# Kernel tuning notes

Measured on AMD Instinct MI355X. Metric: run time of the kernel, lower is better.

Reference implementation:

```python
import jax, jax.numpy as jnp
from jax import lax

D_MODEL = 1024
BATCH = 2
SEQ = 8192
DEPTH = 4
DEC_BATCH = 128
DEC_SEQ = 8
PAST_LEN = 8192

N_A_LAYERS = DEPTH // 2
N_B_LAYERS = DEPTH - N_A_LAYERS
CHUNK = 128
D_SGU = 2 * D_MODEL
SGU_GROUPS = 8
SGU_GROUP_DIM = D_SGU // SGU_GROUPS
HEAD_DIM = 64
N_HEADS = D_MODEL // HEAD_DIM
N_KV_HEADS = max(1, N_HEADS // 8)
GROUP = N_HEADS // N_KV_HEADS
WINDOW = 128
PEER_HEADS = 8
N_KEYS = 128
N_EXPERTS = N_KEYS * N_KEYS
D_KEY = 256
PEER_TOPK = 16
PEER_BLOCK = 256
D_PLE = 256
DEEPNORM_ALPHA = (2.0 * DEPTH) ** 0.25
DEEPNORM_BETA = (8.0 * DEPTH) ** -0.25
LN_EPS = 1e-5


def layer_norm(x, g, b):
    xf = x.astype(jnp.float32)
    mu = jnp.mean(xf, -1, keepdims=True)
    var = jnp.mean(jnp.square(xf - mu), -1, keepdims=True)
    y = (xf - mu) * lax.rsqrt(var + LN_EPS)
    return (y * g.astype(jnp.float32) + b.astype(jnp.float32)).astype(x.dtype)


def alibi_slopes():
    s = [2.0 ** (-8.0 * (h + 1) / N_HEADS) for h in range(N_HEADS)]
    return jnp.asarray(s, jnp.float32).reshape(N_KV_HEADS, GROUP)


def sgu_mixer(x, w_in, b_in, ln_g, ln_b, w_s, b_s, w_out, b_out):
    bsz, L, _ = x.shape
    z = jax.nn.gelu(x @ w_in + b_in)
    u, v = jnp.split(z, 2, axis=-1)
    v = layer_norm(v, ln_g, ln_b)
    c = min(L, CHUNK)
    n = L // c
    mask = jnp.tril(jnp.ones((c, c), bool))
    ws = jnp.where(mask, w_s[:, :c, :c], 0.0)
    vc = v.reshape(bsz, n, c, SGU_GROUPS, SGU_GROUP_DIM)
    mixed = jnp.einsum('gts,bnsgc->bntgc', ws, vc) + b_s[:, :c].T[None, None, :, :, None]
    gated = u * mixed.reshape(bsz, L, D_SGU)
    return gated @ w_out + b_out, v


def shared_kv(h, w_kv):
    bsz, L, _ = h.shape
    kv = (h @ w_kv).reshape(bsz, L, 2, N_KV_HEADS, HEAD_DIM)
    return kv[:, :, 0], kv[:, :, 1]


def sink_softmax(s, mask, sinks):
    s = jnp.where(mask, s, -jnp.inf)
    sink = sinks.astype(jnp.float32)[:, :, None, None]
    m = jnp.maximum(jnp.max(s, -1, keepdims=True), sink)
    p = jnp.exp(s - m)
    return p / (jnp.sum(p, -1, keepdims=True) + jnp.exp(sink - m))


def window_attn_prompt(x, k, v, w_q, sinks, w_o, slopes):
    bsz, S, _ = x.shape
    nb = S // WINDOW
    q = (x @ w_q).reshape(bsz, nb, WINDOW, N_KV_HEADS, GROUP, HEAD_DIM)
    kb = k.reshape(bsz, nb, WINDOW, N_KV_HEADS, HEAD_DIM)
    vb = v.reshape(bsz, nb, WINDOW, N_KV_HEADS, HEAD_DIM)
    pad = ((0, 0), (1, 0), (0, 0), (0, 0), (0, 0))
    kk = jnp.concatenate([jnp.pad(kb, pad)[:, :-1], kb], axis=2)
    vv = jnp.concatenate([jnp.pad(vb, pad)[:, :-1], vb], axis=2)
    s = jnp.einsum('bnqkgd,bnskd->bnkgqs', q, kk).astype(jnp.float32) * (HEAD_DIM ** -0.5)
    qi = jnp.arange(WINDOW)[:, None] + WINDOW
    kj = jnp.arange(2 * WINDOW)[None, :]
    dist = qi - kj
    blk = jnp.arange(nb)[:, None, None]
    valid = (dist >= 0) & (dist < WINDOW) & ((blk > 0) | (kj >= WINDOW))
    s = s - slopes[:, :, None, None] * dist.astype(jnp.float32)
    p = sink_softmax(s, valid[None, :, None, None], sinks)
    o = jnp.einsum('bnkgqs,bnskd->bnqkgd', p.astype(vv.dtype), vv)
    return o.reshape(bsz, S, N_HEADS * HEAD_DIM) @ w_o


def window_attn_sample(x, k_all, v_all, w_q, sinks, w_o, slopes):
    bsz, L, _ = x.shape
    wc = k_all.shape[1] - L
    q = (x @ w_q).reshape(bsz, L, N_KV_HEADS, GROUP, HEAD_DIM)
    s = jnp.einsum('bqkgd,bskd->bkgqs', q, k_all).astype(jnp.float32) * (HEAD_DIM ** -0.5)
    dist = (jnp.arange(L)[:, None] + wc) - jnp.arange(wc + L)[None, :]
    valid = (dist >= 0) & (dist < WINDOW)
    s = s - slopes[:, :, None, None] * dist.astype(jnp.float32)
    p = sink_softmax(s, valid, sinks)
    o = jnp.einsum('bkgqs,bskd->bqkgd', p.astype(v_all.dtype), v_all)
    return o.reshape(bsz, L, N_HEADS * HEAD_DIM) @ w_o


def peer(x, w_q, subkeys, u_tab, v_tab):
    shp = x.shape
    xt = x.reshape(-1, D_MODEL)
    T = xt.shape[0]
    blk = min(PEER_BLOCK, T)
    Tp = -(-T // blk) * blk
    xb = jnp.pad(xt, ((0, Tp - T), (0, 0))).reshape(Tp // blk, blk, D_MODEL)

    def one_block(xs):
        q = (xs @ w_q).reshape(blk, PEER_HEADS, 2, D_KEY // 2)
        s = jnp.einsum('thpc,pnc->thpn', q, subkeys).astype(jnp.float32)
        s1, i1 = lax.top_k(s[:, :, 0], PEER_TOPK)
        s2, i2 = lax.top_k(s[:, :, 1], PEER_TOPK)
        cand = (s1[..., :, None] + s2[..., None, :]).reshape(blk, PEER_HEADS, PEER_TOPK * PEER_TOPK)
        cidx = (i1[..., :, None] * N_KEYS + i2[..., None, :]).reshape(blk, PEER_HEADS, PEER_TOPK * PEER_TOPK)
        top_s, pos = lax.top_k(cand, PEER_TOPK)
        eidx = jnp.take_along_axis(cidx, pos, -1).reshape(blk, PEER_HEADS * PEER_TOPK)
        g = jax.nn.softmax(top_s, -1).reshape(blk, PEER_HEADS * PEER_TOPK)
        act = jax.nn.gelu(jnp.einsum('ted,td->te', u_tab[eidx], xs))
        return jnp.einsum('te,ted->td', g.astype(act.dtype) * act, v_tab[eidx])

    y = lax.map(one_block, xb)
    return y.reshape(Tp, D_MODEL)[:T].reshape(shp)


def setup_inputs(seed: int = 0) -> dict:
    key = jax.random.key(seed)
    ks = iter(jax.random.split(key, 48))

    def nrm(shape, scale):
        return jax.random.normal(next(ks), shape, jnp.float32) * scale

    wc = min(WINDOW, PAST_LEN)
    kvd = N_KV_HEADS * HEAD_DIM
    return {
        "x_prompt": nrm((BATCH, SEQ, D_MODEL), 1.0),
        "x_sample": nrm((DEC_BATCH, DEC_SEQ, D_MODEL), 1.0),
        "cache_k_win": nrm((DEC_BATCH, wc, N_KV_HEADS, HEAD_DIM), 1.0),
        "cache_v_win": nrm((DEC_BATCH, wc, N_KV_HEADS, HEAD_DIM), 1.0),
        "p_prompt": nrm((DEPTH, BATCH, SEQ, D_PLE), 1.0),
        "p_sample": nrm((DEPTH, DEC_BATCH, DEC_SEQ, D_PLE), 1.0),
        "ln1_g": 1.0 + nrm((DEPTH, D_MODEL), 0.02),
        "ln1_b": nrm((DEPTH, D_MODEL), 0.02),
        "ln2_g": 1.0 + nrm((DEPTH, D_MODEL), 0.02),
        "ln2_b": nrm((DEPTH, D_MODEL), 0.02),
        "sgu_w_in": nrm((N_A_LAYERS, D_MODEL, 2 * D_SGU), D_MODEL ** -0.5),
        "sgu_b_in": nrm((N_A_LAYERS, 2 * D_SGU), 0.02),
        "sgu_ln_g": 1.0 + nrm((N_A_LAYERS, D_SGU), 0.02),
        "sgu_ln_b": nrm((N_A_LAYERS, D_SGU), 0.02),
        "sgu_w_s": nrm((N_A_LAYERS, SGU_GROUPS, CHUNK, CHUNK), 0.5 * CHUNK ** -0.5),
        "sgu_b_s": 1.0 + nrm((N_A_LAYERS, SGU_GROUPS, CHUNK), 0.02),
        "sgu_w_out": nrm((N_A_LAYERS, D_SGU, D_MODEL), DEEPNORM_BETA * D_SGU ** -0.5),
        "sgu_b_out": nrm((N_A_LAYERS, D_MODEL), 0.02),
        "attn_w_kv": nrm((D_MODEL, 2 * kvd), D_MODEL ** -0.5),
        "attn_w_q": nrm((N_B_LAYERS, D_MODEL, N_HEADS * HEAD_DIM), D_MODEL ** -0.5),
        "attn_sinks": nrm((N_B_LAYERS, N_HEADS), 0.5),
        "attn_w_o": nrm((N_B_LAYERS, N_HEADS * HEAD_DIM, D_MODEL), DEEPNORM_BETA * (N_HEADS * HEAD_DIM) ** -0.5),
        "peer_w_q": nrm((DEPTH, D_MODEL, PEER_HEADS * D_KEY), D_MODEL ** -0.5),
        "peer_subkeys": nrm((DEPTH, 2, N_KEYS, D_KEY // 2), (D_KEY // 2) ** -0.5),
        "peer_u": nrm((DEPTH, N_EXPERTS, D_MODEL), D_MODEL ** -0.5),
        "peer_v": nrm((DEPTH, N_EXPERTS, D_MODEL), DEEPNORM_BETA * PEER_HEADS ** -0.5),
        "ple_w": nrm((DEPTH, D_PLE, D_MODEL), D_PLE ** -0.5),
        "ple_gate_w": nrm((DEPTH, D_MODEL, D_MODEL), D_MODEL ** -0.5),
        "ple_gate_b": nrm((DEPTH, D_MODEL), 0.02),
    }


def reference(x_prompt, x_sample, cache_k_win, cache_v_win, p_prompt, p_sample,
              ln1_g, ln1_b, ln2_g, ln2_b,
              sgu_w_in, sgu_b_in, sgu_ln_g, sgu_ln_b, sgu_w_s, sgu_b_s, sgu_w_out, sgu_b_out,
              attn_w_kv, attn_w_q, attn_sinks, attn_w_o,
              peer_w_q, peer_subkeys, peer_u, peer_v,
              ple_w, ple_gate_w, ple_gate_b):
    slopes = alibi_slopes()

    def channel_and_ple(h, p, i):
        h = layer_norm(DEEPNORM_ALPHA * h + peer(h, peer_w_q[i], peer_subkeys[i], peer_u[i], peer_v[i]),
                       ln2_g[i], ln2_b[i])
        gate = jax.nn.sigmoid(h @ ple_gate_w[i] + ple_gate_b[i])
        return h + gate * (p @ ple_w[i])

    hp, hs = x_prompt, x_sample
    sgu_rows = []
    kp = vp = k_all = v_all = None
    for i in range(DEPTH):
        if i < N_A_LAYERS:
            a_args = (sgu_w_in[i], sgu_b_in[i], sgu_ln_g[i], sgu_ln_b[i],
                      sgu_w_s[i], sgu_b_s[i], sgu_w_out[i], sgu_b_out[i])
            mp, _ = sgu_mixer(hp, *a_args)
            ms, v_rows = sgu_mixer(hs, *a_args)
            sgu_rows.append(v_rows)
        else:
            if i == N_A_LAYERS:
                kp, vp = shared_kv(hp, attn_w_kv)
                kn, vn = shared_kv(hs, attn_w_kv)
                k_all = jnp.concatenate([cache_k_win.astype(kn.dtype), kn], axis=1)
                v_all = jnp.concatenate([cache_v_win.astype(vn.dtype), vn], axis=1)
            j = i - N_A_LAYERS
            sinks = attn_sinks[j].reshape(N_KV_HEADS, GROUP)
            mp = window_attn_prompt(hp, kp, vp, attn_w_q[j], sinks, attn_w_o[j], slopes)
            ms = window_attn_sample(hs, k_all, v_all, attn_w_q[j], sinks, attn_w_o[j], slopes)
        hp = layer_norm(DEEPNORM_ALPHA * hp + mp, ln1_g[i], ln1_b[i])
        hs = layer_norm(DEEPNORM_ALPHA * hs + ms, ln1_g[i], ln1_b[i])
        hp = channel_and_ple(hp, p_prompt[i], i)
        hs = channel_and_ple(hs, p_sample[i], i)

    wc = cache_k_win.shape[1]
    new_k_win_prompt = kp[:, -WINDOW:]
    new_v_win_prompt = vp[:, -WINDOW:]
    new_k_win_sample = k_all[:, -wc:]
    new_v_win_sample = v_all[:, -wc:]
    new_sgu_v_sample = jnp.stack(sgu_rows, axis=0)
    return (hp, hs, new_k_win_prompt, new_v_win_prompt, new_k_win_sample, new_v_win_sample, new_sgu_v_sample)
```

## Files before the change

### kernel.hip

```cpp
#include <hip/hip_runtime.h>
#include <cstdio>
#include <cstdint>
namespace pg8 {
#define PG8_LAS __attribute__((address_space(3)))
typedef unsigned short bf16_t;
typedef short bf16x8 __attribute__((ext_vector_type(8)));
typedef float f32x4 __attribute__((ext_vector_type(4)));
typedef unsigned u32x4 __attribute__((ext_vector_type(4)));
constexpr int BM = 256, BK = 64, HALF = 128, HTB = HALF * BK * 2  , STAGE_BYTES = 8 * HTB, NXCD = 8, WGM = 8;

__host__ __device__ __forceinline__ int lds_byte(int r, int c) { const int st = (r >> 4) * 2 + (c >> 5), rr = r & 15, cc = c & 31, ob = rr * 64 + cc * 2; return st * 1024 + (ob ^ (((ob >> 9) & 1) << 5)); }
__host__ __device__ __forceinline__ void stage_rc(int b, int& R, int& C) { const int st = b / 1024, sb = b % 1024, swz = sb ^ (((sb >> 9) & 1) << 5); R = (st >> 1) * 16 + swz / 64; C = (st & 1) * 32 + (swz % 64) / 2; }
__host__ __device__ __forceinline__ int perm32(int rho) { const int n = rho >> 4, i = rho & 15; return 8 * (i >> 2) + 4 * n + (i & 3); }

struct Unit { int pm, pn, pb; };
struct Gemm { const bf16_t* A; const bf16_t* Bt; int M, N, K; };

struct StaticOrder {
    int nM, nN, nwg, G, c, mper;
    __host__ __device__ void init(int M, int N, int G_, int c_, int mper_ = 1 << 28) { nM = M / BM; nN = N / BM; nwg = nM * nN; G = G_; c = c_; mper = mper_; }
    __host__ __device__ bool next(int i, Unit& u) const {
        const long L = (long)i * G + c; if (L >= nwg) return false;
        int wgid = (int)L; { const int q = nwg / NXCD, r = nwg % NXCD, xcd = wgid % NXCD, off = wgid / NXCD; wgid = (xcd < r ? xcd * (q + 1) : r * (q + 1) + (xcd - r) * q) + off; }
        const int nig = WGM * nN, gid = wgid / nig, fm = gid * WGM, gsz = (nM - fm) < WGM ? (nM - fm) : WGM;
// ... 512 lines not shown
            }
        }
    }
};

struct EpiQKV {
    static constexpr bool PERM = true, AFTER_DRAIN = false;
    bf16* qb; bf16* kvb; float* out;
    __device__ __forceinline__ void apply4(int row, int col, f32x4 a) const {
        v2u w; w.x = pk2(a[0], a[1]); w.y = pk2(a[2], a[3]); *(v2u*)(qb + (size_t)row * D + col) = w;
    }
    __device__ __forceinline__ void operator()(AccRef acc, const Unit& u, int wr, int wc, int fr, int fq) const {
        asm volatile("" : "+v"(fr), "+v"(fq));
        const int row0 = u.pm * 256 + wr * 64 + fr, cl = wc * 32 + 8 * fq;
        const bool iskv = u.pn >= 4;
#pragma unroll
        for (int ai = 0; ai < 2; ++ai)
#pragma unroll
            for (int m = 0; m < 4; ++m) {
                const int row = row0 + ai * 128 + m * 16;
#pragma unroll
                for (int bj = 0; bj < 2; ++bj) {
                    const f32x4 v0 = acc[ai][bj][m][0], v1 = acc[ai][bj][m][1];
                    v4u w; w.x = pk2(v0[0], v0[1]); w.y = pk2(v0[2], v0[3]); w.z = pk2(v1[0], v1[1]); w.w = pk2(v1[2], v1[3]);
                    const int c = cl + bj * 128;
                    if (!iskv) { *(v4u*)(qb + (size_t)row * D + u.pn * 256 + c) = w; }
                    else {
                        *(v4u*)(kvb + (size_t)row * 256 + c) = w;
                        long widx = -1;
                        size_t base = 0;
                        if (row < TP) { const int s = row & 8191; if (s >= 8064) { widx = (long)(row >> 13) * 128 + (s - 8064); base = (bj == 0) ? O_KP : O_VP; } }
                        else { const int r = row - TP; widx = (long)(r >> 3) * 128 + 120 + (r & 7); base = (bj == 0) ? O_KS : O_VS; }
                        if (widx >= 0) { float* o = out + base + (size_t)widx * 128 + cl; *(f32x4*)o = v0; *(f32x4*)(o + 4) = v1; }
                    }
                }
            }
    }
};

template <class Epi>
__device__ __forceinline__ void sgemm64(Frame& F, const bf16* A, const bf16* Bt, int row_base, int nrt, int nct, int K, const Epi& E) {
    constexpr int PS = 68;
    LAS float* part = (LAS float*)F.lds;
    const int lane = F.lane, fr = lane & 15, fq = lane >> 4, wk = F.wave & 3, wm = F.wave >> 2, kper = K / 4;
    for (int tile = F.bx; tile < nrt * nct; tile += F.G) {
        const int rt = tile / nct, ct = tile % nct, r0 = row_base + rt * 64, c0 = ct * 64;
        f32x4 acc[2][4];
#pragma unroll
        for (int mt = 0; mt < 2; ++mt)
#pragma unroll
            for (int nt = 0; nt < 4; ++nt) acc[mt][nt] = (f32x4){0.f, 0.f, 0.f, 0.f};
        const bf16* Ap = A + (size_t)(r0 + wm * 32 + fr) * K + wk * kper + fq * 8;
        const bf16* Bp = Bt + (size_t)(c0 + fr) * K + wk * kper + fq * 8;
#pragma unroll 4
        for (int ks = 0; ks < kper / 32; ++ks) {
            bf16x8 af[2], bfr[4];
#pragma unroll
            for (int mt = 0; mt < 2; ++mt) af[mt] = *(const bf16x8*)(Ap + (size_t)mt * 16 * K + ks * 32);
#pragma unroll
            for (int nt = 0; nt < 4; ++nt) bfr[nt] = *(const bf16x8*)(Bp + (size_t)nt * 16 * K + ks * 32);
#pragma unroll
            for (int mt = 0; mt < 2; ++mt)
#pragma unroll
                for (int nt = 0; nt < 4; ++nt) acc[mt][nt] = __builtin_amdgcn_mfma_f32_16x16x32_bf16(bfr[nt], af[mt], acc[mt][nt], 0, 0, 0);
        }
#pragma unroll
        for (int mt = 0; mt < 2; ++mt)
#pragma unroll
            for (int nt = 0; nt < 4; ++nt) *(LAS f32x4*)(part + (size_t)((wk * 64 + wm * 32 + mt * 16 + fr) * PS + nt * 16 + 4 * fq)) = acc[mt][nt];
        __syncthreads();
        {
            const int row = F.tid >> 3, cg = (F.tid & 7) * 8;
            f32x4 s0 = (f32x4){0.f, 0.f, 0.f, 0.f}, s1 = (f32x4){0.f, 0.f, 0.f, 0.f};
#pragma unroll
            for (int w = 0; w < 4; ++w) { s0 += *(const LAS f32x4*)(part + (size_t)((w * 64 + row) * PS + cg)); s1 += *(const LAS f32x4*)(part + (size_t)((w * 64 + row) * PS + cg + 4)); }
            E.apply4(r0 + row, c0 + cg, s0); E.apply4(r0 + row, c0 + cg + 4, s1);
        }
        __syncthreads();
    }
}

__device__ __forceinline__ void p0_transpose_item(const float* W, int K, int N, bf16* WT, int row_off, LAS float* scr, int item, int lane) {
    const int nblk = N / 32, kb = item / nblk, nb = item % nblk, k0 = 64 * kb, n0 = 32 * nb;
    float tv[32];
#pragma unroll
    for (int i = 0; i < 32; ++i) { const int kk = 2 * i + (lane >> 5); tv[i] = W[(size_t)(k0 + kk) * N + n0 + (lane & 31)]; }
#pragma unroll
    for (int i = 0; i < 32; ++i) { const int kk = 2 * i + (lane >> 5); scr[kk * 33 + (lane & 31)] = tv[i]; }
    LDS_WAIT(); asm volatile("" ::: "memory");
    const int c = lane & 7;
#pragma unroll
    for (int j = 0; j < 4; ++j) { const int n = (lane >> 3) + 8 * j; const LAS float* s = scr + (8 * c) * 33 + n;
        v4u o; o.x = pk2(s[0 * 33], s[1 * 33]); o.y = pk2(s[2 * 33], s[3 * 33]); o.z = pk2(s[4 * 33], s[5 * 33]); o.w = pk2(s[6 * 33], s[7 * 33]);
        *(v4u*)(WT + (size_t)(row_off + n0 + n) * K + k0 + 8 * c) = o; }
    LDS_WAIT(); asm volatile("" ::: "memory");
}
__device__ __forceinline__ void p0_cvt(const float* src, bf16* dst, size_t n8, size_t gt, size_t ngt) {
    for (size_t i = gt; i < n8; i += 4 * ngt) {
        f32x4 a[4], b[4];
#pragma unroll
        for (int r = 0; r < 4; ++r) { const size_t j = (i + r * ngt < n8) ? i + r * ngt : i; a[r] = *(const f32x4*)(src + j * 8); b[r] = *(const f32x4*)(src + j * 8 + 4); }
#pragma unroll
        for (int r = 0; r < 4; ++r) {
            if (i + r * ngt < n8) {
                v4u w; w.x = pk2(a[r][0], a[r][1]); w.y = pk2(a[r][2], a[r][3]); w.z = pk2(b[r][0], b[r][1]); w.w = pk2(b[r][2], b[r][3]);
                *(v4u*)(dst + (i + r * ngt) * 8) = w;
            }
        }
    }
}
__device__ __forceinline__ void p0_cvt8(const float* src, unsigned char* dst, size_t n16, float scale, size_t gt, size_t ngt) {
    for (size_t i = gt; i < n16; i += 4 * ngt) {
        f32x4 a[4][4];
#pragma unroll
        for (int r = 0; r < 4; ++r) { const size_t j = (i + r * ngt < n16) ? i + r * ngt : i;
#pragma unroll
            for (int c = 0; c < 4; ++c) a[r][c] = *(const f32x4*)(src + j * 16 + 4 * c); }
#pragma unroll
        for (int r = 0; r < 4; ++r) {
            if (i + r * ngt < n16) {
                v4u w;
#pragma unroll
                for (int c = 0; c < 4; ++c) {
                    const f32x4 q = a[r][c] * scale;
                    int x = __builtin_amdgcn_cvt_pk_fp8_f32(q[0], q[1], 0, false);
                    x = __builtin_amdgcn_cvt_pk_fp8_f32(q[2], q[3], x, true);
                    w[c] = (unsigned)x;
                }
                *(v4u*)(dst + (i + r * ngt) * 16) = w;
            }
        }
    }
}
__device__ __forceinline__ void table_filler(Frame& F, int layer, int which, int nwg) {
    const int rem = nwg % F.G;
    int k = F.bx, n = F.G;
    if (rem) { if (F.bx < rem) return; k = F.bx - rem; n = F.G - rem; }
    const float* src = inp(which ? IN_PV : IN_PU) + (size_t)layer * NEXP * D;
    unsigned char* dst = (unsigned char*)(F.ws + (which ? WS_PV : WS_PU)) + (size_t)layer * NEXP * D;
    p0_cvt8(src, dst, (size_t)NEXP * D / 16, which ? 16.f : 64.f, (size_t)k * 512 + F.tid, (size_t)n * 512);
}
__device__ __forceinline__ void phase_prologue(Frame& F) {
    unsigned char* ws = F.ws;
    const int gw = F.bx * NWAVES + F.wave, NGW = F.G * NWAVES;
    const size_t gt = (size_t)F.bx * 512 + F.tid, ngt = (size_t)F.G * 512;
    LAS float* scr = (LAS float*)(F.lds + F.wave * 16384);
    {
        constexpr int I_WIN = (1024 / 64) * (4096 / 32), I_WOUT = (2048 / 64) * (1024 / 32), I_SQ = (1024 / 64) * (1024 / 32), I_KV = (1024 / 64) * (256 / 32), I_PLE = (256 / 64) * (1024 / 32);
        constexpr int NIT = 2 * I_WIN + 2 * I_WOUT + 2 * I_SQ + I_KV + 2 * I_SQ + 4 * I_PLE + 4 * I_SQ;
        for (int it = gw; it < NIT; it += NGW) {
            int r = it;
            if (r < 2 * I_WIN) { const int l = r / I_WIN; p0_transpose_item(inp(IN_WIN) + (size_t)l * 1024 * 4096, 1024, 4096, (bf16*)(ws + WS_WIN) + (size_t)l * 4096 * 1024, 0, scr, r % I_WIN, F.lane); continue; } r -= 2 * I_WIN;
            if (r < 2 * I_WOUT) { const int l = r / I_WOUT; p0_transpose_item(inp(IN_WOUT) + (size_t)l * 2048 * 1024, 2048, 1024, (bf16*)(ws + WS_WOUT) + (size_t)l * 1024 * 2048, 0, scr, r % I_WOUT, F.lane); continue; } r -= 2 * I_WOUT;
            if (r < I_SQ) { p0_transpose_item(inp(IN_WQ), 1024, 1024, (bf16*)(ws + WS_WQKV), 0, scr, r, F.lane); continue; } r -= I_SQ;
            if (r < I_SQ) { p0_transpose_item(inp(IN_WQ) + (size_t)1024 * 1024, 1024, 1024, (bf16*)(ws + WS_WQ1), 0, scr, r, F.lane); continue; } r -= I_SQ;
            if (r < I_KV) { p0_transpose_item(inp(IN_WKV), 1024, 256, (bf16*)(ws + WS_WQKV), 1024, scr, r, F.lane); continue; } r -= I_KV;
            if (r < 2 * I_SQ) { const int l = r / I_SQ; p0_transpose_item(inp(IN_WO) + (size_t)l * 1024 * 1024, 1024, 1024, (bf16*)(ws + WS_WO) + (size_t)l * 1024 * 1024, 0, scr, r % I_SQ, F.lane); continue; } r -= 2 * I_SQ;
            if (r < 4 * I_PLE) { const int l = r / I_PLE; p0_transpose_item(inp(IN_PLEW) + (size_t)l * 256 * 1024, 256, 1024, (bf16*)(ws + WS_PLE) + (size_t)l * 1024 * 256, 0, scr, r % I_PLE, F.lane); continue; } r -= 4 * I_PLE;
            { const int l = r / I_SQ; p0_transpose_item(inp(IN_GW) + (size_t)l * 1024 * 1024, 1024, 1024, (bf16*)(ws + WS_GATE) + (size_t)l * 1024 * 1024, 0, scr, r % I_SQ, F.lane); }
        }
    }
    __syncthreads();
    {
        LAS float* sk = (LAS float*)F.lds;
        LAS float* wq = (LAS float*)(F.lds + 128 * 132 * 4);
        for (int it = F.bx; it < 1024; it += F.G) {
            const int l = it >> 8, hp = (it >> 4) & 15, dc = it & 15, p = hp & 1;
            const float* skg = inp(IN_SUBK) + ((size_t)(l * 2 + p) * 128) * 128;
            const float* wqg = inp(IN_PWQ) + (size_t)l * 1024 * 2048 + (size_t)(dc * 64) * 2048 + hp * 128;
            for (int i = F.tid; i < 128 * 32; i += 512) *(LAS f32x4*)(sk + (i >> 5) * 132 + (i & 31) * 4) = *(const f32x4*)(skg + (size_t)i * 4);
            for (int i = F.tid; i < 64 * 32; i += 512) *(LAS f32x4*)(wq + (i >> 5) * 132 + (i & 31) * 4) = *(const f32x4*)(wqg + (size_t)(i >> 5) * 2048 + (i & 31) * 4);
// ... 181 lines not shown
            for (int j = 0; j < 4; ++j) s += (v[r][j][0] + v[r][j][1]) + (v[r][j][2] + v[r][j][3]);
            const float mean = wave_sum(s) * (1.f / D); float s2 = 0.f;
#pragma unroll
            for (int j = 0; j < 4; ++j) { v[r][j] = v[r][j] - mean; s2 += (v[r][j][0] * v[r][j][0] + v[r][j][1] * v[r][j][1]) + (v[r][j][2] * v[r][j][2] + v[r][j][3] * v[r][j][3]); }
            const float rstd = __builtin_amdgcn_rsqf(wave_sum(s2) * (1.f / D) + LN_EPS);
            if (m < T) {
#pragma unroll
                for (int j = 0; j < 4; ++j) {
                    const f32x4 y = v[r][j] * rstd * gv[j] + bv[j];
                    v2u o; o.x = pk2(y[0], y[1]); o.y = pk2(y[2], y[3]);
                    *(v2u*)(hb + (size_t)m * D + 4 * lane + 256 * j) = o;
                }
            }
        }
    }
}

__device__ __forceinline__ unsigned f2key(float s) { const unsigned u = __builtin_bit_cast(unsigned, s); return (u & 0x80000000u) ? ~u : (u | 0x80000000u); }
__device__ __forceinline__ float key2f(unsigned k, unsigned mask) { const unsigned u = (k & 0x80000000u) ? (k & 0x7fffffffu) : ~k; return __builtin_bit_cast(float, u & ~mask); }
__device__ __forceinline__ void ce_desc(unsigned& x, unsigned& y) { const unsigned hi = x > y ? x : y, lo = x > y ? y : x; x = hi; y = lo; }
__device__ __forceinline__ void sort16(unsigned (&a)[16]) {
#pragma unroll
    for (int k = 2; k <= 16; k <<= 1)
#pragma unroll
        for (int j = k >> 1; j > 0; j >>= 1)
#pragma unroll
            for (int i = 0; i < 16; ++i) { const int l = i ^ j; if (l > i) { if ((i & k) == 0) ce_desc(a[i], a[l]); else ce_desc(a[l], a[i]); } }
}
__device__ __forceinline__ void merge16(unsigned (&top)[16], const unsigned (&g)[16]) {
#pragma unroll
    for (int i = 0; i < 16; ++i) top[i] = top[i] > g[15 - i] ? top[i] : g[15 - i];
#pragma unroll
    for (int j = 8; j > 0; j >>= 1)
#pragma unroll
        for (int i = 0; i < 16; ++i) { const int l = i ^ j; if (l > i) ce_desc(top[i], top[l]); }
}
__device__ __forceinline__ void top16_of_128(const unsigned* sp, int p, unsigned (&top)[16]) {
    unsigned nx[16];
#pragma unroll
    for (int i = 0; i < 16; ++i) nx[i] = sp[(size_t)i * T];
#pragma unroll 1
    for (int grp = 0; grp < 8; ++grp) {
        unsigned g[16];
#pragma unroll
        for (int i = 0; i < 16; ++i) g[i] = (f2key(p ? bfhi(nx[i]) : bflo(nx[i])) & ~127u) | (unsigned)(127 - (grp * 16 + i));
        if (grp < 7) {
#pragma unroll
            for (int i = 0; i < 16; ++i) nx[i] = sp[(size_t)((grp + 1) * 16 + i) * T];
        }
        sort16(g);
        if (grp == 0) {
#pragma unroll
            for (int i = 0; i < 16; ++i) top[i] = g[i];
        } else merge16(top, g);
    }
}
__device__ __forceinline__ void top16x2_of_128(const unsigned* sp, unsigned (&t1)[16], unsigned (&t2)[16]) {
    unsigned nx[16];
#pragma unroll
    for (int i = 0; i < 16; ++i) nx[i] = sp[(size_t)i * T];
#pragma unroll 1
    for (int grp = 0; grp < 8; ++grp) {
        unsigned g1[16], g2[16];
#pragma unroll
        for (int i = 0; i < 16; ++i) { const unsigned ix = (unsigned)(127 - (grp * 16 + i)); g1[i] = (f2key(bflo(nx[i])) & ~127u) | ix; g2[i] = (f2key(bfhi(nx[i])) & ~127u) | ix; }
        if (grp < 7) {
#pragma unroll
            for (int i = 0; i < 16; ++i) nx[i] = sp[(size_t)((grp + 1) * 16 + i) * T];
        }
        sort16(g1); sort16(g2);
        if (grp == 0) {
#pragma unroll
            for (int i = 0; i < 16; ++i) { t1[i] = g1[i]; t2[i] = g2[i]; }
        } else { merge16(t1, g1); merge16(t2, g2); }
    }
}
__device__ __forceinline__ void phase_topk(Frame& F) {
    unsigned char* ws = F.ws;
    const unsigned* SC = (const unsigned*)(ws + WS_SC);
    int* eidx = (int*)(ws + WS_EIDX); float* gwt = (float*)(ws + WS_GW);
    LAS unsigned char* ib = F.lds + F.tid * 32;
    const int tpb = (T + F.G - 1) / F.G, t0 = F.bx * tpb, cnt = (T - t0) < tpb ? (T - t0 > 0 ? T - t0 : 0) : tpb;
    const int nit = cnt * 8, left = nit > 512 ? nit - 512 : 0;
    const bool split16 = (left == 32);
    const bool pairs = !split16 && left > 0 && left <= 256;
    for (int rnd = 0; rnd < 2; ++rnd) {
        int it; bool act, wr; int pp = 0;
        if (rnd == 0) { it = F.tid; act = it < nit; wr = act; }
        else if (split16) { it = 512 + (F.tid >> 4); act = true; wr = (F.tid & 15) == 0; }
        else if (pairs) { it = 512 + (F.tid >> 1); pp = F.tid & 1; act = (F.tid >> 1) < left; wr = act && pp == 0; }
        else { it = 512 + F.tid; act = it < nit; wr = act; }
        if (rnd == 1 && left == 0) break;
        if (__builtin_amdgcn_readfirstlane(__ballot(act) == 0ull ? 1 : 0)) continue;
        const int itc = act ? it : 0;
        const int h = itc / cnt, t = t0 + itc % cnt;
        unsigned l1[16], l2[16];
        if (rnd == 1 && split16) {
            const int lst = (F.tid >> 3) & 1, part = F.tid & 7;
            const unsigned* sp = SC + (size_t)(h * 128 + part * 16) * T + t;
            unsigned g[16], o[16];
#pragma unroll
            for (int i = 0; i < 16; ++i) { const unsigned w = sp[(size_t)i * T]; g[i] = (f2key(lst ? bfhi(w) : bflo(w)) & ~127u) | (unsigned)(127 - (part * 16 + i)); }
            sort16(g);
#pragma unroll
            for (int i = 0; i < 16; ++i) o[i] = (unsigned)__builtin_amdgcn_update_dpp(0, (int)g[i], 0xB1, 0xF, 0xF, true);
            merge16(g, o);
#pragma unroll
            for (int i = 0; i < 16; ++i) o[i] = (unsigned)__builtin_amdgcn_update_dpp(0, (int)g[i], 0x4E, 0xF, 0xF, true);
            merge16(g, o);
#pragma unroll
            for (int i = 0; i < 16; ++i) o[i] = (unsigned)__builtin_amdgcn_ds_bpermute((F.lane ^ 4) << 2, (int)g[i]);
            merge16(g, o);
#pragma unroll
            for (int i = 0; i < 16; ++i) o[i] = (unsigned)__builtin_amdgcn_update_dpp(0, (int)g[i], 0x128, 0xF, 0xF, true);
#pragma unroll
            for (int i = 0; i < 16; ++i) { l1[i] = lst ? o[i] : g[i]; l2[i] = lst ? g[i] : o[i]; }
        } else if (rnd == 1 && pairs) {
            top16_of_128(SC + (size_t)(h * 128) * T + t, pp, l1);
#pragma unroll
            for (int i = 0; i < 16; ++i) l2[i] = (unsigned)__builtin_amdgcn_update_dpp(0, (int)l1[i], 0xB1, 0xF, 0xF, true);
            if (pp) {
#pragma unroll
                for (int i = 0; i < 16; ++i) { const unsigned x = l1[i]; l1[i] = l2[i]; l2[i] = x; }
            }
        } else {
            top16x2_of_128(SC + (size_t)(h * 128) * T + t, l1, l2);
        }
        float v1[16], v2[16];
#pragma unroll
        for (int i = 0; i < 16; ++i) { v1[i] = key2f(l1[i], 127u); v2[i] = key2f(l2[i], 127u); ib[i] = (unsigned char)(127u - (l1[i] & 127u)); ib[16 + i] = (unsigned char)(127u - (l2[i] & 127u)); }
        unsigned c[4][16];
        {
            int k = 0;
#pragma unroll
            for (int a = 0; a < 16; ++a)
#pragma unroll
                for (int b = 0; b < 16; ++b)
                    if ((a + 1) * (b + 1) <= 16) { c[k >> 4][k & 15] = (f2key(v1[a] + v2[b]) & ~255u) | (unsigned)(255 - (16 * a + b)); ++k; }
#pragma unroll
            for (; k < 64; ++k) c[k >> 4][k & 15] = 0u;
        }
        sort16(c[0]); sort16(c[1]); sort16(c[2]); sort16(c[3]);
        merge16(c[0], c[1]); merge16(c[0], c[2]); merge16(c[0], c[3]);
        float e[16], sum = 0.f; const float mx = key2f(c[0][0], 255u);
#pragma unroll
        for (int i = 0; i < 16; ++i) { e[i] = fexp2((key2f(c[0][i], 255u) - mx) * 1.4426950408889634f); sum += e[i]; }
        const float inv = 1.0f / sum;
        int* eo = eidx + (size_t)t * 128 + h * 16; float* go = gwt + (size_t)t * 128 + h * 16;
        LDS_WAIT();
#pragma unroll
        for (int i = 0; i < 16; ++i) {
            const unsigned ab = 255u - (c[0][i] & 255u);
            const int i1 = ib[ab >> 4], i2 = ib[16 + (ab & 15u)];
            if (wr) { eo[i] = i1 * 128 + i2; go[i] = e[i] * inv; }
        }
        LDS_WAIT();
    }
}

constexpr float PU_SCALE = 64.f, PV_SCALE = 16.f, Y_AK = 4.f;
typedef _Float16 h2v __attribute__((ext_vector_type(2)));
constexpr int G_NR = 64, G_SH = 8;
typedef unsigned u2v __attribute__((ext_vector_type(2)));
__device__ __forceinline__ float reduce4(float p0, float p1, float p2, float p3) {
    const u2v r01 = __builtin_amdgcn_permlane32_swap(__builtin_bit_cast(unsigned, p0), __builtin_bit_cast(unsigned, p1), false, false);
    const u2v r23 = __builtin_amdgcn_permlane32_swap(__builtin_bit_cast(unsigned, p2), __builtin_bit_cast(unsigned, p3), false, false);
    const unsigned a0 = r01.x, a1 = r01.y, b0 = r23.x, b1 = r23.y;
    const float s01 = __builtin_bit_cast(float, a0) + __builtin_bit_cast(float, a1), s23 = __builtin_bit_cast(float, b0) + __builtin_bit_cast(float, b1);
    const u2v q = __builtin_amdgcn_permlane16_swap(__builtin_bit_cast(unsigned, s01), __builtin_bit_cast(unsigned, s23), false, false);
    const unsigned q0 = q.x, q1 = q.y;
    return row16_sum(__builtin_bit_cast(float, q0) + __builtin_bit_cast(float, q1));
}
__device__ __forceinline__ void gsort2(unsigned& ka0, unsigned& kb0, unsigned& ka1, unsigned& kb1, int lane) {
#pragma unroll
    for (int k = 2; k <= 128; k <<= 1)
#pragma unroll
        for (int j = k >> 1; j > 0; j >>= 1)
#pragma unroll
            for (int s = 0; s < 2; ++s) {
                unsigned& ka = s ? ka1 : ka0; unsigned& kb = s ? kb1 : kb0;
                if (j == 64) { const unsigned lo = ka < kb ? ka : kb, hi = ka < kb ? kb : ka; ka = lo; kb = hi; }
                else {
                    const unsigned pa = (unsigned)__builtin_amdgcn_ds_bpermute((lane ^ j) << 2, (int)ka), pb = (unsigned)__builtin_amdgcn_ds_bpermute((lane ^ j) << 2, (int)kb);
                    const bool lower = (lane & j) == 0;
                    const bool upa = (k >= 128) ? true : ((lane & k) == 0);
                    const bool upb = (k >= 128) ? true : ((k == 64) ? false : ((lane & k) == 0));
                    const unsigned mna = ka < pa ? ka : pa, mxa = ka < pa ? pa : ka;
                    const unsigned mnb = kb < pb ? kb : pb, mxb = kb < pb ? pb : kb;
                    ka = (upa == lower) ? mna : mxa; kb = (upb == lower) ? mnb : mxb;
                }
            }
}
__device__ __forceinline__ void gsort4(unsigned (&ka_)[4], unsigned (&kb_)[4], int lane) {
#pragma unroll
    for (int k = 2; k <= 128; k <<= 1)
#pragma unroll
        for (int j = k >> 1; j > 0; j >>= 1) {
            if (j == 64) {
#pragma unroll
                for (int s = 0; s < 4; ++s) { const unsigned lo = ka_[s] < kb_[s] ? ka_[s] : kb_[s], hi = ka_[s] < kb_[s] ? kb_[s] : ka_[s]; ka_[s] = lo; kb_[s] = hi; }
// ... 356 lines not shown
    F.MISC = (volatile LAS unsigned*)(F.lds + MISC_OFF);
    const int wave0 = __builtin_amdgcn_readfirstlane(threadIdx.x >> 6);
    F.tid = threadIdx.x; F.lane = F.tid & 63; F.wave = wave0;
    F.G = gridDim.x;
    F.out = args.out; F.ws = args.ws; F.ctl = (gu32*)(args.ws + WS_CTL);
    GAS unsigned char* wsg = (GAS unsigned char*)args.ws;
    unsigned char* ws = args.ws;
    for (int u = F.tid; u < (LDS_BYTES - LDSCTL_OFF) / 4; u += NWAVES * 64) ((LAS unsigned*)(F.lds + LDSCTL_OFF))[u] = 0u;
    __syncthreads();
    XcdBarrier bar; bar.bar = (unsigned*)(F.ctl + CW_BAR); bar.x = 0; bar.st = nullptr;
    if (MK_N_LAUNCHES == 1) bar = xcd_barrier_post((unsigned*)(F.ctl + CW_BAR), F.MISC + 8);

    for (int it = 2 * args.ph_lo; it < 2 * args.ph_hi; ++it) {
        const int ph = it >> 1;
        int cls = (ph < 2) ? ph + 8 : ((ph - 2) & 7);
        if (cls == 1 && ph >= 18) cls = 10;
        const bool twice = ((DBG_REP >> cls) & 1) != 0;
        if (!(it & 1) && !twice) continue;
        const bool dry = !(it & 1);
#define FRESH() do { int l_; asm volatile("v_mbcnt_lo_u32_b32 %0, -1, 0\n\tv_mbcnt_hi_u32_b32 %0, -1, %0" : "=v"(l_)); F.lane = l_; F.wave = wave0; F.tid = wave0 * 64 + l_; } while (0)
        unsigned char* wsf = args.ws; asm volatile("" : "+s"(wsf));
        asm volatile("" : "+s"(wsg)); ws = (unsigned char*)wsg; F.ws = ws;
        int bx = blockIdx.x, gx = gridDim.x; asm volatile("" : "+s"(bx), "+s"(gx)); F.G = gx; F.bx = bx;
        if (ph == 0) {
            FRESH(); if (PHM(0)) phase_prologue(F);
        } else if (ph == 1) {
            FRESH();
            if (PHM(2)) {
                pg8::Gemm g2{(const bf16*)(ws + WS_PBF), (const bf16*)(ws + WS_PLE), 4 * T, 1024, 256};
                pg8::StaticOrder S2; S2.init(4 * T, 1024, F.G, (bx + 192) % F.G, T / 256);
                EpiBf E2{(bf16*)(ws + WS_PP), 1024};
                pg8::gemm_phase<EpiBf, pg8::StaticOrder, true, true>(F.lds, g2, S2, E2, F.tid);
            }
        } else {
            const int qq = ph - 2, layer = qq >> 3, sub = qq & 7;
            bf16* HBc = (bf16*)(ws + ((layer & 1) ? WS_HB2 : WS_HB));
            bf16* HBn = (bf16*)(ws + ((layer & 1) ? WS_HB : WS_HB2));
            if (sub == 0) {
                FRESH();
                if (!PHM(1)) {} else if (layer < 2) {
                    pg8::Gemm g{HBc, (const bf16*)(ws + WS_WIN) + (size_t)layer * 4096 * 1024, T, 4096, 1024};
                    pg8::StaticOrder S; S.init(T, 4096, F.G, bx);
                    EpiZ E{(bf16*)(ws + WS_Z), inp(IN_BIN) + layer * 4096, (float*)(ws + WS_STATS)};
                    pg8::gemm_phase<EpiZ, pg8::StaticOrder, true, true>(F.lds, g, S, E, F.tid);
                    FRESH(); table_filler(F, layer, 0, (T / 256) * 16);
                } else if (PHM(3)) {
                    const bool first = (layer == 2);
                    pg8::Gemm g{HBc, (const bf16*)(ws + (first ? WS_WQKV : WS_WQ1)), first ? T : TP, first ? 1280 : 1024, 1024};
                    pg8::StaticOrder S; S.init(first ? T : TP, first ? 1280 : 1024, F.G, bx);
                    EpiQKV E{(bf16*)(ws + WS_QB), (bf16*)(ws + WS_KVB), F.out};
                    pg8::gemm_phase<EpiQKV, pg8::StaticOrder, true, true>(F.lds, g, S, E, F.tid);
                    FRESH();
                    if (!first) sgemm64(F, g.A, g.Bt, TP, TS / 64, 16, g.K, E);
                    if (first) table_filler(F, layer, 0, (T / 256) * 5);
                }
            } else if (sub == 1) {
                FRESH();
                if (layer < 2) { if (PHM(4)) phase_spatial(F, layer); } else { F.ws = wsf; if (PHM(5)) phase_attn(F, layer - 2); }
            } else if (sub == 2 && PHM(6)) {
                FRESH();
                const bool isa = layer < 2;
                pg8::Gemm g{isa ? (const bf16*)(ws + WS_GATED) : (const bf16*)(ws + WS_ATT),
                            isa ? (const bf16*)(ws + WS_WOUT) + (size_t)layer * 1024 * 2048 : (const bf16*)(ws + WS_WO) + (size_t)(layer - 2) * 1024 * 1024, TP, 1024, isa ? 2048 : 1024};
                pg8::StaticOrder S; S.init(TP, 1024, F.G, bx);
                EpiPre E{(bf16*)(ws + WS_PRE), HBc, isa ? inp(IN_BOUT) + layer * 1024 : nullptr};
                pg8::gemm_phase<EpiPre, pg8::StaticOrder, true, true>(F.lds, g, S, E, F.tid);
                FRESH(); sgemm64(F, g.A, g.Bt, TP, TS / 64, 16, g.K, E);
            } else if (sub == 3 && PHM(7)) {
                FRESH();
                phase_ln1(F, layer, HBc);
            } else if (sub == 4 && PHM(8)) {
                FRESH();
                pg8::Gemm g{(const bf16*)(ws + WS_WQK) + (size_t)layer * 2048 * 1024, HBc, 2048, T, 1024};
                pg8::StaticOrder S; S.init(2048, T, F.G, bx);
                EpiF32 E{(unsigned*)(ws + WS_SC), T};
                pg8::gemm_phase<EpiF32, pg8::StaticOrder, true, true>(F.lds, g, S, E, F.tid);
                FRESH(); table_filler(F, layer, 1, 8 * (T / 256));
                if (layer == 3) table_filler(F, layer, 0, 8 * (T / 256));
            } else if (sub == 5 && PHM(9)) {
                FRESH();
                phase_topk(F);
            } else if (sub == 6 && PHM(10)) {
                FRESH();
                phase_gather(F, layer, HBc, dry);
            } else if (sub == 7 && PHM(11)) {
                FRESH();
                pg8::Gemm g{HBc, (const bf16*)(ws + WS_GATE) + (size_t)layer * 1024 * 1024, TP, 1024, 1024};
                pg8::StaticOrder S; S.init(TP, 1024, F.G, bx);
                EpiGate E{HBc, HBn, (const bf16*)(ws + WS_PP) + (size_t)layer * T * 1024, inp(IN_GB) + layer * 1024, layer == 3 ? F.out : nullptr};
                pg8::gemm_phase<EpiGate, pg8::StaticOrder, true, true>(F.lds, g, S, E, F.tid);
                FRESH(); sgemm64(F, g.A, g.Bt, TP, TS / 64, 16, g.K, E);
            }
        }
        const bool same_wg_seam = (MK_N_LAUNCHES == 1) && (ph >= 2) && (((ph - 2) & 7) == 5);
        if (ph == 1 && MK_N_LAUNCHES == 1) { }
        else if (same_wg_seam) { asm volatile("s_waitcnt vmcnt(0)" ::: "memory"); __syncthreads(); }
        else if (it + 1 < 2 * args.ph_hi) { int l_; asm volatile("v_mbcnt_lo_u32_b32 %0, -1, 0\n\tv_mbcnt_hi_u32_b32 %0, -1, %0" : "=v"(l_)); xcd_barrier(bar, wave0 * 64 + l_); if ((DBG_REP >> 11) & 1) xcd_barrier(bar, wave0 * 64 + l_); }
    }
}

extern "C" void kernel_launch(void* const* d_in, const int* in_sizes, int n_in, void* d_out, int out_size, void* d_ws, size_t ws_size, hipStream_t stream) {
    static int grid = 0;
    if (grid == 0) {
        if (n_in != 29 || (size_t)out_size != O_END || ws_size < WS_END) {
            fprintf(stderr, "kernel_launch: built for 29 inputs, %zu outputs, >= %zu bytes of workspace; got n_in %d, out %d, ws %zu; nothing launched\n", (size_t)O_END, (size_t)WS_END, n_in, out_size, ws_size);
            grid = -1; return;
        }
        int dev = 0, cus = 0;
        if (hipGetDevice(&dev) != hipSuccess || hipDeviceGetAttribute(&cus, hipDeviceAttributeMultiprocessorCount, dev) != hipSuccess) { grid = -1; return; }
        if (hipFuncSetAttribute((const void*)yoco_fwd, hipFuncAttributeMaxDynamicSharedMemorySize, LDS_BYTES) != hipSuccess) { fprintf(stderr, "kernel_launch: hipFuncSetAttribute failed\n"); grid = -1; return; }
        (void)hipGetLastError();
        grid = cus;
    }
    if (grid < 0) return;
    if (hipMemsetAsync((char*)d_ws + WS_CTL, 0, CTL_ZERO_BYTES, stream) != hipSuccess) { fprintf(stderr, "kernel_launch: hipMemsetAsync failed\n"); return; }
    Args a{};
    for (int i = 0; i < 29; ++i) a.in[i] = (const float*)d_in[i];
    a.out = (float*)d_out; a.ws = (unsigned char*)d_ws;
#if MK_N_LAUNCHES == 1
    a.ph_lo = 0; a.ph_hi = NPHASE;
    hipLaunchKernelGGL(yoco_fwd, dim3(grid), dim3(NWAVES * 64), LDS_BYTES, stream, a);
#else
    for (int ph = 0; ph < NPHASE; ++ph) { a.ph_lo = ph; a.ph_hi = ph + 1; hipLaunchKernelGGL(yoco_fwd, dim3(grid), dim3(NWAVES * 64), LDS_BYTES, stream, a); }
#endif
    const hipError_t le = hipPeekAtLastError();
    if (le != hipSuccess) fprintf(stderr, "kernel_launch: launch failed: %s (grid %d)\n", hipGetErrorName(le), grid);
}
```

Baseline: 3.584 ms.

## Vectorise weight transpose loads, drop split16 topk path, gate gather dry flag

```diff
diff --git a/kernel.hip b/kernel.hip
--- a/kernel.hip
+++ b/kernel.hip
@@ -618,11 +618,11 @@
 
 __device__ __forceinline__ void p0_transpose_item(const float* W, int K, int N, bf16* WT, int row_off, LAS float* scr, int item, int lane) {
     const int nblk = N / 32, kb = item / nblk, nb = item % nblk, k0 = 64 * kb, n0 = 32 * nb;
-    float tv[32];
-#pragma unroll
-    for (int i = 0; i < 32; ++i) { const int kk = 2 * i + (lane >> 5); tv[i] = W[(size_t)(k0 + kk) * N + n0 + (lane & 31)]; }
-#pragma unroll
-    for (int i = 0; i < 32; ++i) { const int kk = 2 * i + (lane >> 5); scr[kk * 33 + (lane & 31)] = tv[i]; }
+    f32x4 tv[8];
+#pragma unroll
+    for (int i = 0; i < 8; ++i) { const int kk = 8 * i + (lane >> 3); tv[i] = *(const f32x4*)(W + (size_t)(k0 + kk) * N + n0 + (lane & 7) * 4); }
+#pragma unroll
+    for (int i = 0; i < 8; ++i) { const int kk = 8 * i + (lane >> 3); LAS float* d = scr + kk * 33 + (lane & 7) * 4; d[0] = tv[i][0]; d[1] = tv[i][1]; d[2] = tv[i][2]; d[3] = tv[i][3]; }
     LDS_WAIT(); asm volatile("" ::: "memory");
     const int c = lane & 7;
 #pragma unroll
@@ -970,12 +970,10 @@
     LAS unsigned char* ib = F.lds + F.tid * 32;
     const int tpb = (T + F.G - 1) / F.G, t0 = F.bx * tpb, cnt = (T - t0) < tpb ? (T - t0 > 0 ? T - t0 : 0) : tpb;
     const int nit = cnt * 8, left = nit > 512 ? nit - 512 : 0;
-    const bool split16 = (left == 32);
-    const bool pairs = !split16 && left > 0 && left <= 256;
+    const bool pairs = left > 0 && left <= 256;
     for (int rnd = 0; rnd < 2; ++rnd) {
         int it; bool act, wr; int pp = 0;
         if (rnd == 0) { it = F.tid; act = it < nit; wr = act; }
-        else if (split16) { it = 512 + (F.tid >> 4); act = true; wr = (F.tid & 15) == 0; }
         else if (pairs) { it = 512 + (F.tid >> 1); pp = F.tid & 1; act = (F.tid >> 1) < left; wr = act && pp == 0; }
         else { it = 512 + F.tid; act = it < nit; wr = act; }
         if (rnd == 1 && left == 0) break;
@@ -983,27 +981,7 @@
         const int itc = act ? it : 0;
         const int h = itc / cnt, t = t0 + itc % cnt;
         unsigned l1[16], l2[16];
-        if (rnd == 1 && split16) {
-            const int lst = (F.tid >> 3) & 1, part = F.tid & 7;
-            const unsigned* sp = SC + (size_t)(h * 128 + part * 16) * T + t;
-            unsigned g[16], o[16];
-#pragma unroll
-            for (int i = 0; i < 16; ++i) { const unsigned w = sp[(size_t)i * T]; g[i] = (f2key(lst ? bfhi(w) : bflo(w)) & ~127u) | (unsigned)(127 - (part * 16 + i)); }
-            sort16(g);
-#pragma unroll
-            for (int i = 0; i < 16; ++i) o[i] = (unsigned)__builtin_amdgcn_update_dpp(0, (int)g[i], 0xB1, 0xF, 0xF, true);
-            merge16(g, o);
-#pragma unroll
-            for (int i = 0; i < 16; ++i) o[i] = (unsigned)__builtin_amdgcn_update_dpp(0, (int)g[i], 0x4E, 0xF, 0xF, true);
-            merge16(g, o);
-#pragma unroll
-            for (int i = 0; i < 16; ++i) o[i] = (unsigned)__builtin_amdgcn_ds_bpermute((F.lane ^ 4) << 2, (int)g[i]);
-            merge16(g, o);
-#pragma unroll
-            for (int i = 0; i < 16; ++i) o[i] = (unsigned)__builtin_amdgcn_update_dpp(0, (int)g[i], 0x128, 0xF, 0xF, true);
-#pragma unroll
-            for (int i = 0; i < 16; ++i) { l1[i] = lst ? o[i] : g[i]; l2[i] = lst ? g[i] : o[i]; }
-        } else if (rnd == 1 && pairs) {
+        if (rnd == 1 && pairs) {
             top16_of_128(SC + (size_t)(h * 128) * T + t, pp, l1);
 #pragma unroll
             for (int i = 0; i < 16; ++i) l2[i] = (unsigned)__builtin_amdgcn_update_dpp(0, (int)l1[i], 0xB1, 0xF, 0xF, true);
@@ -1526,7 +1504,7 @@
                 phase_topk(F);
             } else if (sub == 6 && PHM(10)) {
                 FRESH();
-                phase_gather(F, layer, HBc, dry);
+                phase_gather(F, layer, HBc, ((DBG_REP >> 6) & 1) ? dry : false);
             } else if (sub == 7 && PHM(11)) {
                 FRESH();
                 pg8::Gemm g{HBc, (const bf16*)(ws + WS_GATE) + (size_t)layer * 1024 * 1024, TP, 1024, 1024};
```

After: 3.570 ms. Within noise of the previous version (-0.4%).
